# Kernel tuning notes

Measured on AMD Instinct MI355X. Metric: run time of the kernel, lower is better.

Reference implementation:

```python
"""One inference step (DEPTH layers) of a hybrid decoder with parallel head groups.

Each layer: adaLN-modulated sandwich-RMSNorm around (a) a token-mixing sub-layer whose
mixing width D_MODEL is split into two head groups fed by ONE combined input projection:
  * retention group (RetNet, 8 heads, multi-scale decay, rotary, chunkwise-recurrent)
  * chunked spatial-gating group (gMLP SGU, 8 channel groups, causal 128x128 W_s per group)
whose outputs are concatenated and sent through ONE output projection; and (b) a dense
squared-ReLU MLP. Same weights serve a prompt group and a sample group.

Inputs:
  x_prompt  (BATCH, SEQ, D_MODEL)          positions 0..SEQ-1
  x_sample  (DEC_BATCH, DEC_SEQ, D_MODEL)  positions PAST_LEN..PAST_LEN+DEC_SEQ-1
  state_ret (DEPTH, DEC_BATCH, RET_HEADS, RET_DK, RET_DV) retention state after PAST_LEN tokens
  c_prompt  (BATCH, D_MODEL), c_sample (DEC_BATCH, D_MODEL) conditioning vectors
  weights with a leading DEPTH axis.
Outputs (tuple):
  y_prompt          (BATCH, SEQ, D_MODEL)
  y_sample          (DEC_BATCH, DEC_SEQ, D_MODEL)
  state_ret_prompt  (DEPTH, BATCH, RET_HEADS, RET_DK, RET_DV)     retention state after SEQ tokens
  state_ret_sample  (DEPTH, DEC_BATCH, RET_HEADS, RET_DK, RET_DV) retention state after PAST_LEN+DEC_SEQ tokens
  sgu_v_sample      (DEPTH, DEC_BATCH, DEC_SEQ, SGU_WIDTH)        normalised v rows of the new 128-chunk
"""
import jax, jax.numpy as jnp
from jax import lax
import numpy as np

D_MODEL = 2048
BATCH = 4
SEQ = 2048
DEPTH = 1
DEC_BATCH = 128
DEC_SEQ = 8
PAST_LEN = 16384

RET_WIDTH = D_MODEL // 2
SGU_WIDTH = D_MODEL - RET_WIDTH
RET_HEADS = 8
RET_DK = RET_WIDTH // RET_HEADS
RET_DV = RET_WIDTH // RET_HEADS
SGU_GROUPS = 8
SGU_CH = SGU_WIDTH // SGU_GROUPS
CHUNK = 128
D_FF = 4 * D_MODEL
IN_WIDTH = 4 * RET_WIDTH + 2 * SGU_WIDTH
ROPE_THETA = 10000.0
EPS = 1e-6


def rmsnorm(x, g):
    xf = x.astype(jnp.float32)
    y = xf * lax.rsqrt(jnp.mean(xf * xf, axis=-1, keepdims=True) + EPS) * g.astype(jnp.float32)
    return y.astype(x.dtype)


def layernorm(x, g, b):
    xf = x.astype(jnp.float32)
    mu = jnp.mean(xf, axis=-1, keepdims=True)
    var = jnp.mean(jnp.square(xf - mu), axis=-1, keepdims=True)
    y = (xf - mu) * lax.rsqrt(var + EPS)
    if g is not None:
        y = y * g.astype(jnp.float32) + b.astype(jnp.float32)
    return y.astype(x.dtype)


def rotary(x, pos):
    d = x.shape[-1]
    inv = 1.0 / (ROPE_THETA ** (jnp.arange(0, d, 2, dtype=jnp.float32) / d))
    ang = pos.astype(jnp.float32)[:, None] * inv[None, :]
    cos = jnp.cos(ang)[None, :, None, :]
    sin = jnp.sin(ang)[None, :, None, :]
    xf = x.astype(jnp.float32)
    x1, x2 = xf[..., : d // 2], xf[..., d // 2:]
    return jnp.concatenate([x1 * cos - x2 * sin, x1 * sin + x2 * cos], axis=-1)


def retention(q, k, v, s0, clen):
    """Chunkwise-recurrent retention, exact per-token causal.
    q, k: (B, L, H, DK) f32; v: (B, L, H, DV); s0: (B, H, DK, DV) f32.
    o_n = q_n S_n with S_n = gamma S_{n-1} + k_n^T v_n."""
    B, L, H, _ = q.shape
    n = L // clen

    def chunks(t):
        return t.astype(jnp.float32).reshape(B, n, clen, H, t.shape[-1]).transpose(1, 0, 3, 2, 4)

    qc, kc, vc = chunks(q), chunks(k), chunks(v)
    lg = jnp.log(1.0 - jnp.power(2.0, -5.0 - jnp.arange(H, dtype=jnp.float32)))
    idx = jnp.arange(clen, dtype=jnp.float32)
    diff = idx[:, None] - idx[None, :]
    dmask = jnp.where(diff[None] >= 0, jnp.exp(jnp.maximum(diff, 0.0)[None] * lg[:, None, None]), 0.0)
    cross = jnp.exp((idx + 1.0)[None, :] * lg[:, None])
    sdec = jnp.exp((clen - 1.0 - idx)[None, :] * lg[:, None])
    cdec = jnp.exp(clen * lg)

    def step(S, inp):
        qb, kb, vb = inp
        scores = jnp.einsum('bhnd,bhmd->bhnm', qb, kb) * dmask[None]
        o = jnp.einsum('bhnm,bhme->bhne', scores, vb) \
            + jnp.einsum('bhnd,bhde->bhne', qb, S) * cross[None, :, :, None]
        S_new = S * cdec[None, :, None, None] \
            + jnp.einsum('bhmd,bhme->bhde', kb * sdec[None, :, :, None], vb)
        return S_new, o

    S, o = lax.scan(step, s0.astype(jnp.float32), (qc, kc, vc))
    o = o.transpose(1, 0, 3, 2, 4).reshape(B, L, H, vc.shape[-1])
    return o, S


def spatial_gate(vn, w_s, b_s, clen):
    """gMLP spatial gating inside 128-aligned chunks, causal (lower-triangular W_s).
    vn: (B, L, SGU_WIDTH); w_s: (G, CHUNK, CHUNK); b_s: (G, CHUNK)."""
    B, L, _ = vn.shape
    n = L // clen
    vr = vn.reshape(B, n, clen, SGU_GROUPS, SGU_CH)
    tri = jnp.tril(jnp.ones((clen, clen), dtype=w_s.dtype))
    w = w_s[:, :clen, :clen] * tri[None]
    s = jnp.einsum('gts,bnsgc->bntgc', w, vr) + b_s[:, :clen].T[None, None, :, :, None]
    return s.reshape(B, L, SGU_WIDTH)


def hybrid_layer(x, c, pos, s0, w_ada, b_ada, g_pre_mix, g_post_mix, g_pre_ffn, g_post_ffn,
                 w_in, w_s, b_s, ln_g, ln_b, w_o, w_ff1, w_ff2):
    B, L, _ = x.shape
    dt = x.dtype
    mod = (jax.nn.silu(c.astype(jnp.float32)) @ w_ada.astype(jnp.float32) + b_ada.astype(jnp.float32)).astype(dt)
    sh1, sc1, gt1, sh2, sc2, gt2 = jnp.split(mod[:, None, :], 6, axis=-1)

    h = rmsnorm(x, g_pre_mix) * (1 + sc1) + sh1
    z = h @ w_in
    q, k, v, g, u, vs = jnp.split(z, np.cumsum([RET_WIDTH] * 4 + [SGU_WIDTH])[:].tolist(), axis=-1)
    q = rotary(q.reshape(B, L, RET_HEADS, RET_DK), pos)
    k = rotary(k.reshape(B, L, RET_HEADS, RET_DK), pos) * (RET_DK ** -0.5)
    v = v.reshape(B, L, RET_HEADS, RET_DV)
    clen = min(CHUNK, L)
    o, S = retention(q, k, v, s0, clen)
    o = layernorm(o, None, None).astype(dt).reshape(B, L, RET_WIDTH)
    ret_out = jax.nn.silu(g) * o

    u = jax.nn.gelu(u)
    vn = layernorm(jax.nn.gelu(vs), ln_g, ln_b)
    sgu_out = u * spatial_gate(vn, w_s, b_s, clen)

    m = jnp.concatenate([ret_out, sgu_out], axis=-1) @ w_o
    x = x + gt1 * rmsnorm(m, g_post_mix)

    h2 = rmsnorm(x, g_pre_ffn) * (1 + sc2) + sh2
    f = jnp.square(jax.nn.relu(h2 @ w_ff1)) @ w_ff2
    x = x + gt2 * rmsnorm(f, g_post_ffn)
    return x, S, vn


def setup_inputs(seed: int = 0) -> dict:
    key = jax.random.key(seed)
    ks = jax.random.split(key, 24)
    f32 = jnp.float32
    nrm = lambda k, shape, s: jax.random.normal(k, shape, f32) * s
    return {
        "x_prompt": nrm(ks[0], (BATCH, SEQ, D_MODEL), 1.0),
        "x_sample": nrm(ks[1], (DEC_BATCH, DEC_SEQ, D_MODEL), 1.0),
        "state_ret": nrm(ks[2], (DEPTH, DEC_BATCH, RET_HEADS, RET_DK, RET_DV), 0.1),
        "c_prompt": nrm(ks[3], (BATCH, D_MODEL), 1.0),
        "c_sample": nrm(ks[4], (DEC_BATCH, D_MODEL), 1.0),
        "w_ada": nrm(ks[5], (DEPTH, D_MODEL, 6 * D_MODEL), D_MODEL ** -0.5),
        "b_ada": nrm(ks[6], (DEPTH, 6 * D_MODEL), 0.02),
        "g_pre_mix": 1.0 + nrm(ks[7], (DEPTH, D_MODEL), 0.02),
        "g_post_mix": 1.0 + nrm(ks[8], (DEPTH, D_MODEL), 0.02),
        "g_pre_ffn": 1.0 + nrm(ks[9], (DEPTH, D_MODEL), 0.02),
        "g_post_ffn": 1.0 + nrm(ks[10], (DEPTH, D_MODEL), 0.02),
        "w_in": nrm(ks[11], (DEPTH, D_MODEL, IN_WIDTH), D_MODEL ** -0.5),
        "w_s": nrm(ks[12], (DEPTH, SGU_GROUPS, CHUNK, CHUNK), 0.5 * CHUNK ** -0.5),
        "b_s": 1.0 + nrm(ks[13], (DEPTH, SGU_GROUPS, CHUNK), 0.02),
        "ln_g": 1.0 + nrm(ks[14], (DEPTH, SGU_WIDTH), 0.02),
        "ln_b": nrm(ks[15], (DEPTH, SGU_WIDTH), 0.02),
        "w_o": nrm(ks[16], (DEPTH, RET_WIDTH + SGU_WIDTH, D_MODEL), (RET_WIDTH + SGU_WIDTH) ** -0.5),
        "w_ff1": nrm(ks[17], (DEPTH, D_MODEL, D_FF), D_MODEL ** -0.5),
        "w_ff2": nrm(ks[18], (DEPTH, D_FF, D_MODEL), D_FF ** -0.5),
    }


def reference(x_prompt, x_sample, state_ret, c_prompt, c_sample, w_ada, b_ada, g_pre_mix,
              g_post_mix, g_pre_ffn, g_post_ffn, w_in, w_s, b_s, ln_g, ln_b, w_o, w_ff1, w_ff2):
    pos_prompt = jnp.arange(SEQ, dtype=jnp.int32)
    pos_sample = PAST_LEN + jnp.arange(DEC_SEQ, dtype=jnp.int32)
    yp, ys = x_prompt, x_sample
    sp_list, ss_list, vs_list = [], [], []
    for l in range(DEPTH):
        w = (w_ada[l], b_ada[l], g_pre_mix[l], g_post_mix[l], g_pre_ffn[l], g_post_ffn[l],
             w_in[l], w_s[l], b_s[l], ln_g[l], ln_b[l], w_o[l], w_ff1[l], w_ff2[l])
        s0_prompt = jnp.zeros((BATCH, RET_HEADS, RET_DK, RET_DV), jnp.float32)
        yp, sp, _ = hybrid_layer(yp, c_prompt, pos_prompt, s0_prompt, *w)
        ys, ss, vn_s = hybrid_layer(ys, c_sample, pos_sample, state_ret[l], *w)
        sp_list.append(sp)
        ss_list.append(ss)
        vs_list.append(vn_s)
    state_ret_prompt = jnp.stack(sp_list)
    state_ret_sample = jnp.stack(ss_list)
    sgu_v_sample = jnp.stack(vs_list)
    return (yp, ys, state_ret_prompt, state_ret_sample, sgu_v_sample)
```

## Files before the change

kernel.hip:

```cpp
#include <hip/hip_runtime.h>
#include <hip/hip_cooperative_groups.h>
#include <cstdio>
#include <cstdint>
namespace cg = cooperative_groups;

#ifndef MK_MULTI
#define MK_MULTI 0
#endif

#define LAS __attribute__((address_space(3)))
typedef unsigned short bf16;
typedef unsigned v4u __attribute__((ext_vector_type(4)));
typedef unsigned v2u __attribute__((ext_vector_type(2)));
typedef float f32x4 __attribute__((ext_vector_type(4)));
typedef float f32x2 __attribute__((ext_vector_type(2)));
typedef short bf16x8 __attribute__((ext_vector_type(8)));
typedef short s16x4 __attribute__((ext_vector_type(4)));

namespace pg8 {
typedef unsigned short bf16_t;
typedef unsigned u32x4 __attribute__((ext_vector_type(4)));
constexpr int BM = 256, BK = 64, HALF = 128, HTB = HALF * BK * 2, STAGE_BYTES = 8 * HTB, NXCD = 8, WGM = 8;

__host__ __device__ __forceinline__ int lds_byte(int r, int c) { const int st = (r >> 4) * 2 + (c >> 5), rr = r & 15, cc = c & 31, ob = rr * 64 + cc * 2; return st * 1024 + (ob ^ (((ob >> 9) & 1) << 5)); }
__host__ __device__ __forceinline__ void stage_rc(int b, int& R, int& C) { const int st = b / 1024, sb = b % 1024, swz = sb ^ (((sb >> 9) & 1) << 5); R = (st >> 1) * 16 + swz / 64; C = (st & 1) * 32 + (swz % 64) / 2; }
__host__ __device__ __forceinline__ int perm32(int rho) { const int n = rho >> 4, i = rho & 15; return 8 * (i >> 2) + 4 * n + (i & 3); }

struct Unit { int pm, pn; };
struct Gemm { const bf16_t* A; const bf16_t* Bt; int M, N, K; };

struct StaticOrder {
    int nM, nN, nwg, G, c;
    __host__ __device__ void init(int M, int N, int G_, int c_) { nM = M / BM; nN = N / BM; nwg = nM * nN; G = G_; c = c_; }
    __host__ __device__ bool next(int i, Unit& u) const {
        const long L = (long)i * G + c; if (L >= nwg) return false;
        int wgid = (int)L; { const int q = nwg / NXCD, r = nwg % NXCD, xcd = wgid % NXCD, off = wgid / NXCD; wgid = (xcd < r ? xcd * (q + 1) : r * (q + 1) + (xcd - r) * q) + off; }
        const int nig = WGM * nN, gid = wgid / nig, fm = gid * WGM, gsz = (nM - fm) < WGM ? (nM - fm) : WGM;
        u.pm = fm + ((wgid % nig) % gsz); u.pn = (wgid % nig) / gsz; return true;
    }
    __device__ __forceinline__ void a_ready(const Unit&) const {}
    __device__ __forceinline__ void done(const Unit&) const {}
};

__device__ __forceinline__ unsigned cvt_pk_bf16(float lo, float hi) { unsigned r; asm volatile("v_cvt_pk_bf16_f32 %0, %1, %2" : "=v"(r) : "v"(lo), "v"(hi)); return r; }

__device__ __forceinline__ float sigmoidf_(float y) { return __builtin_amdgcn_rcpf(1.0f + __expf(-y)); }
__device__ __forceinline__ float silu_(float x) { return x * sigmoidf_(x); }
__device__ __forceinline__ float gelu_tanh_(float x) { return x * sigmoidf_(1.5957691216057308f * (x + 0.044715f * x * x * x)); }

template <int ACT> struct EpiBf16 {
    static constexpr bool PERM = true, AFTER_DRAIN = false;
    bf16_t* O; int ldc;
    __device__ __forceinline__ float act(float v, int sec) const {
        if (ACT == 1) { if (sec == 3) return silu_(v); if (sec >= 4) return gelu_tanh_(v); return v; }
        if (ACT == 2) { const float r = v > 0.f ? v : 0.f; return r * r; }
        return v;
    }
    __device__ __forceinline__ void operator()(const f32x4 (&acc)[2][2][4][2], const Unit& u, int wr, int wc, int fr, int fq) const {
        const int row0 = u.pm * BM + wr * 64 + fr; const int colt = u.pn * BM; const int sec = colt >> 10;
        const int col0 = colt + wc * 32 + 8 * fq;
#pragma unroll
        for (int ai = 0; ai < 2; ++ai)
#pragma unroll
            for (int m = 0; m < 4; ++m) { bf16_t* rowp = O + (size_t)(row0 + ai * HALF + m * 16) * ldc + col0;
#pragma unroll
                for (int bj = 0; bj < 2; ++bj) { f32x4 v0 = acc[ai][bj][m][0], v1 = acc[ai][bj][m][1];
                    if (ACT != 0) {
#pragma unroll
                        for (int e = 0; e < 4; ++e) { v0[e] = act(v0[e], sec); v1[e] = act(v1[e], sec); } }
                    u32x4 w; w.x = cvt_pk_bf16(v0[0], v0[1]); w.y = cvt_pk_bf16(v0[2], v0[3]); w.z = cvt_pk_bf16(v1[0], v1[1]); w.w = cvt_pk_bf16(v1[2], v1[3]);
                    *(u32x4*)(rowp + bj * HALF) = w; } }
    }
};

template <class Epi, class Sched, bool ALIGN_EPI = false, bool SP2 = false>
__device__ __forceinline__ void gemm_phase(LAS unsigned char* lds, const Gemm g, const Sched& S, const Epi& E) {
    const int tid = threadIdx.x, wid = __builtin_amdgcn_readfirstlane(tid >> 6), lane = tid & 63, wr = wid >> 2, wc = wid & 3, fr = lane & 15, fq = lane >> 4;
    const int K = g.K, nt = K / BK;
    unsigned voffA[2], voffB[2];
#pragma unroll
    for (int i = 0; i < 2; ++i) { int R, C; stage_rc(tid * 16 + i * 8192, R, C); const int Rb = Epi::PERM ? ((R & ~31) + perm32(R & 31)) : R;
        voffA[i] = (unsigned)(R * K + C) * 2u; voffB[i] = (unsigned)(Rb * K + C) * 2u; }
    const size_t kstep = (size_t)(BK * 2);
    const size_t hstep = (size_t)HALF * K * 2;
    const size_t tstep = 2 * hstep;
    const unsigned ldsw = (unsigned)wid * 1024u;
    const int aoff = lds_byte(wr * 64 + fr, fq * 8), boff = lds_byte(wc * 32 + fr, fq * 8);
#define PG8_SA(b, h) (((b) * 2 + (h)) * HTB)
#define PG8_SB(b, h) ((4 + (b) * 2 + (h)) * HTB)
#define PG8_STAGE(bufoff, gbase, voff) do { _Pragma("unroll") for (int _i = 0; _i < 2; ++_i) \
        __builtin_amdgcn_global_load_lds((const unsigned*)((const char*)(gbase) + (voff)[_i]), (LAS unsigned*)(lds + (bufoff) + ldsw + _i * 8192), 16, 0, 0); } while (0)
#define PG8_LDA(dst, b, h) do { _Pragma("unroll") for (int m = 0; m < 4; ++m) _Pragma("unroll") for (int k = 0; k < 2; ++k) dst[m][k] = *(const LAS bf16x8*)(lds + PG8_SA(b, h) + aoff + m * 2048 + k * 1024); } while (0)
#define PG8_LDB(dst, b, h) do { _Pragma("unroll") for (int n = 0; n < 2; ++n) _Pragma("unroll") for (int k = 0; k < 2; ++k) dst[n][k] = *(const LAS bf16x8*)(lds + PG8_SB(b, h) + boff + n * 2048 + k * 1024); } while (0)
#define PG8_MMA(ai, bj, At, Bt) do { __builtin_amdgcn_s_setprio(1); _Pragma("unroll") for (int m = 0; m < 4; ++m) _Pragma("unroll") for (int n = 0; n < 2; ++n) _Pragma("unroll") for (int k = 0; k < 2; ++k) \
        acc[ai][bj][m][n] = __builtin_amdgcn_mfma_f32_16x16x32_bf16(Bt[n][k], At[m][k], acc[ai][bj][m][n], 0, 0, 0); __builtin_amdgcn_s_setprio(0); } while (0)
#define PG8_WAIT_V(n) asm volatile("s_waitcnt vmcnt(" #n ")" ::: "memory")
#define PG8_WAIT_L(n) asm volatile("s_waitcnt lgkmcnt(" #n ")" ::: "memory")
#define PG8_BAR __builtin_amdgcn_s_barrier()
#define PG8_SCHED __builtin_amdgcn_sched_barrier(0)
    Unit cur, nxt; int ui = 0;
    if (!S.next(0, cur)) return;
    f32x4 acc[2][2][4][2];
#pragma unroll
    for (int a = 0; a < 2; ++a)
#pragma unroll
        for (int b = 0; b < 2; ++b)
#pragma unroll
            for (int m = 0; m < 4; ++m)
#pragma unroll
                for (int n = 0; n < 2; ++n) acc[a][b][m][n] = (f32x4){0.f, 0.f, 0.f, 0.f};
    bf16x8 At[4][2], B0[2][2], B1[2][2];
    const char* cA = (const char*)g.A + (size_t)cur.pm * tstep; const char* cB = (const char*)g.Bt + (size_t)cur.pn * tstep;
    S.a_ready(cur);
    if constexpr (SP2) {
        PG8_STAGE(PG8_SB(0, 0), cB, voffB); PG8_STAGE(PG8_SB(0, 1), cB + hstep, voffB); PG8_STAGE(PG8_SA(0, 0), cA, voffA); PG8_STAGE(PG8_SA(0, 1), cA + hstep, voffA);
        if (wr == 1) PG8_BAR;
        PG8_WAIT_V(2); PG8_BAR;
        PG8_STAGE(PG8_SB(1, 0), cB + kstep, voffB); PG8_STAGE(PG8_SA(1, 0), cA + kstep, voffA); PG8_STAGE(PG8_SB(1, 1), cB + hstep + kstep, voffB);
        PG8_WAIT_V(6); PG8_BAR;
    } else {
        PG8_STAGE(PG8_SB(0, 0), cB, voffB); PG8_STAGE(PG8_SA(0, 0), cA, voffA); PG8_STAGE(PG8_SB(0, 1), cB + hstep, voffB); PG8_STAGE(PG8_SA(0, 1), cA + hstep, voffA);
        if (wr == 1) PG8_BAR;
        PG8_WAIT_V(4); PG8_BAR;
        PG8_STAGE(PG8_SB(1, 0), cB + kstep, voffB); PG8_STAGE(PG8_SA(1, 0), cA + kstep, voffA); PG8_STAGE(PG8_SB(1, 1), cB + hstep + kstep, voffB);
        PG8_WAIT_V(6); PG8_BAR;
    }
    for (;;) {
        const bool has_next = S.next(ui + 1, nxt);
        const char* nA = has_next ? (const char*)g.A + (size_t)nxt.pm * tstep : cA; const char* nB = has_next ? (const char*)g.Bt + (size_t)nxt.pn * tstep : cB;
        for (int t = 0; t < nt; t += 2) {
            const bool last = (t == nt - 2);
            const char* a1 = cA + (size_t)(t + 1) * kstep;
            const char* a2 = last ? nA : cA + (size_t)(t + 2) * kstep; const char* b2 = last ? nB : cB + (size_t)(t + 2) * kstep;
            const char* a3 = a2 + kstep; const char* b3 = b2 + kstep;
            if (last && has_next) S.a_ready(nxt);
            if constexpr (SP2) {
            PG8_LDB(B0, 0, 0); PG8_LDB(B1, 0, 1); PG8_SCHED; PG8_LDA(At, 0, 0); PG8_STAGE(PG8_SA(1, 1), a1 + hstep, voffA);
            PG8_WAIT_V(8); PG8_WAIT_L(0); PG8_BAR; PG8_MMA(0, 0, At, B0); PG8_MMA(0, 1, At, B1); PG8_BAR; PG8_SCHED;
            PG8_LDA(At, 0, 1); PG8_STAGE(PG8_SB(0, 0), b2, voffB); PG8_STAGE(PG8_SB(0, 1), b2 + hstep, voffB); PG8_STAGE(PG8_SA(0, 0), a2, voffA);
            PG8_WAIT_V(8); PG8_WAIT_L(0); PG8_BAR; PG8_MMA(1, 0, At, B0); PG8_MMA(1, 1, At, B1); PG8_BAR; PG8_SCHED;
            PG8_LDB(B0, 1, 0); PG8_LDB(B1, 1, 1); PG8_SCHED; PG8_LDA(At, 1, 0); PG8_STAGE(PG8_SA(0, 1), a2 + hstep, voffA);
            PG8_WAIT_V(8); PG8_WAIT_L(0); PG8_BAR; PG8_MMA(0, 0, At, B0); PG8_MMA(0, 1, At, B1); PG8_BAR; PG8_SCHED;
            PG8_LDA(At, 1, 1); PG8_STAGE(PG8_SB(1, 0), b3, voffB); PG8_STAGE(PG8_SB(1, 1), b3 + hstep, voffB); PG8_STAGE(PG8_SA(1, 0), a3, voffA);
            PG8_WAIT_V(8); PG8_WAIT_L(0); PG8_BAR; PG8_MMA(1, 0, At, B0); PG8_MMA(1, 1, At, B1); PG8_BAR; PG8_SCHED;
            } else {
            PG8_LDB(B0, 0, 0); PG8_SCHED; PG8_LDA(At, 0, 0); PG8_STAGE(PG8_SA(1, 1), a1 + hstep, voffA);
            PG8_WAIT_L(8); PG8_BAR; PG8_WAIT_L(0); PG8_MMA(0, 0, At, B0); PG8_BAR; PG8_SCHED;
            PG8_LDB(B1, 0, 1); PG8_STAGE(PG8_SB(0, 0), b2, voffB);
            PG8_BAR; PG8_WAIT_L(0); PG8_MMA(0, 1, At, B1); PG8_BAR;
            PG8_LDA(At, 0, 1); PG8_STAGE(PG8_SA(0, 0), a2, voffA);
            PG8_BAR; PG8_WAIT_L(0); PG8_MMA(1, 0, At, B0); PG8_BAR; PG8_SCHED;
            PG8_STAGE(PG8_SB(0, 1), b2 + hstep, voffB);
            PG8_WAIT_V(6); PG8_BAR; PG8_MMA(1, 1, At, B1); PG8_BAR;
            PG8_LDB(B0, 1, 0); PG8_SCHED; PG8_LDA(At, 1, 0); PG8_STAGE(PG8_SA(0, 1), a2 + hstep, voffA);
            PG8_WAIT_L(8); PG8_BAR; PG8_WAIT_L(0); PG8_MMA(0, 0, At, B0); PG8_BAR; PG8_SCHED;
            PG8_LDB(B1, 1, 1); PG8_STAGE(PG8_SB(1, 0), b3, voffB);
            PG8_BAR; PG8_WAIT_L(0); PG8_MMA(0, 1, At, B1); PG8_BAR;
            PG8_LDA(At, 1, 1); PG8_STAGE(PG8_SA(1, 0), a3, voffA);
            PG8_BAR; PG8_WAIT_L(0); PG8_MMA(1, 0, At, B0); PG8_BAR; PG8_SCHED;
            PG8_STAGE(PG8_SB(1, 1), b3 + hstep, voffB);
            PG8_WAIT_V(6); PG8_BAR; PG8_MMA(1, 1, At, B1); PG8_BAR;
            }
        }
        if constexpr (ALIGN_EPI) { if (wr == 0) PG8_BAR; }
        if constexpr (!Epi::AFTER_DRAIN) { E(acc, cur, wr, wc, fr, fq); S.done(cur); }
        if (!has_next) break;
#pragma unroll
        for (int a = 0; a < 2; ++a)
#pragma unroll
            for (int b = 0; b < 2; ++b)
#pragma unroll
                for (int m = 0; m < 4; ++m)
#pragma unroll
                    for (int n = 0; n < 2; ++n) acc[a][b][m][n] = (f32x4){0.f, 0.f, 0.f, 0.f};
        cur = nxt; cA = nA; cB = nB; ++ui;
        if constexpr (ALIGN_EPI) { if (wr == 1) PG8_BAR; }
    }
    PG8_WAIT_V(0);
    if constexpr (!ALIGN_EPI) { if (wr == 0) PG8_BAR; }
    PG8_BAR;
#undef PG8_SA
#undef PG8_SB
#undef PG8_STAGE
#undef PG8_LDA
#undef PG8_LDB
#undef PG8_MMA
#undef PG8_WAIT_V
#undef PG8_WAIT_L
#undef PG8_BAR
#undef PG8_SCHED
}
}

constexpr int NWAVES = 8, NTHREADS = 512;
constexpr int D = 2048, MP = 8192, MS = 1024, M = MP + MS, LP = 2048, LS = 8, BP = 4, BS = 128;
constexpr int INW = 6144, DFF = 8192, NH = 8, DK = 128, SGW = 1024, NMOD = 6 * D, NMODROWS = BP + BS;
constexpr int NCH = LP / 128;
constexpr int PAST = 16384;
constexpr float EPS = 1e-6f;
constexpr int ZQ = 0, ZK = 1024, ZV = 2048, ZG = 3072, ZU = 4096, ZVS = 5120;
constexpr size_t OUT_Y = 0, OUT_SP = (size_t)M * D, OUT_SS = OUT_SP + (size_t)BP * NH * DK * DK, OUT_VN = OUT_SS + (size_t)BS * NH * DK * DK;
constexpr size_t MiB = 1u << 20;
constexpr size_t WS_WIN = 1 * MiB, WS_WO = 25 * MiB, WS_W1 = 33 * MiB, WS_W2 = 65 * MiB, WS_MOD = 97 * MiB, WS_ROPE = 104 * MiB;
constexpr size_t WS_H = 106 * MiB, WS_CAT = 142 * MiB, WS_MB = 178 * MiB, WS_VN = 214 * MiB, WS_Z = 230 * MiB, WS_KV = 338 * MiB, WS_SPV = 370 * MiB;
constexpr size_t WS_F1 = 230 * MiB, WS_END = 386 * MiB;
static_assert(WS_F1 + (size_t)M * DFF * 2 <= WS_END, "f1 overlay");
static_assert(WS_Z + (size_t)M * INW * 2 <= WS_KV, "z");
constexpr int LDS_BYTES = 147456;
constexpr int RS = 272, TILE_B = 128 * RS;
static_assert(4 * TILE_B <= LDS_BYTES, "tiles");

struct Args { const float* in[19]; float* out; unsigned char* ws; int ph_lo, ph_hi; };

__device__ __forceinline__ unsigned pk2(float lo, float hi) { return pg8::cvt_pk_bf16(lo, hi); }
__device__ __forceinline__ float bf_lo(unsigned u) { return __uint_as_float(u << 16); }
__device__ __forceinline__ float bf_hi(unsigned u) { return __uint_as_float(u & 0xffff0000u); }
__device__ __forceinline__ float bf1(bf16 b) { return __uint_as_float(((unsigned)b) << 16); }
__device__ __forceinline__ bf16 f2bf(float f) { return (bf16)(pk2(f, 0.f) & 0xffffu); }
__device__ __forceinline__ float wave_sum(float v) {
#pragma unroll
    for (int o = 1; o < 64; o <<= 1) v += __shfl_xor(v, o);
    return v;
}
__device__ __forceinline__ float sum16(float v) { v += __shfl_xor(v, 1); v += __shfl_xor(v, 2); v += __shfl_xor(v, 4); v += __shfl_xor(v, 8); return v; }
__device__ __forceinline__ float log2gamma(int h) { return log2f(1.0f - exp2f(-5.0f - (float)h)); }
__device__ __forceinline__ int modrow(int m) { return m < MP ? (m >> 11) : BP + ((m - MP) >> 3); }

__device__ __forceinline__ bf16x8 ld_row(LAS unsigned char* tile, int r0, int k0, int lane) {
    return *(const LAS bf16x8*)(tile + (r0 + (lane & 15)) * RS + (k0 + 8 * (lane >> 4)) * 2);
}
__device__ __forceinline__ unsigned tr_base(LAS unsigned char* tile, int c0, int lane) {
    const int g = lane >> 4, i = lane & 15, q = i >> 2, p = i & 3;
    return (unsigned)(uintptr_t)(tile + (8 * g + q) * RS + (c0 + 4 * p) * 2);
}
__device__ __forceinline__ bf16x8 ld_tr(unsigned base, const int OFF) {
    s16x4 lo, hi;
    asm volatile("ds_read_b64_tr_b16 %0, %2 offset:%3\n\tds_read_b64_tr_b16 %1, %2 offset:%4\n\ts_waitcnt lgkmcnt(0)" : "=&v"(lo), "=&v"(hi) : "v"(base), "n"(OFF), "n"(OFF + 4 * RS) : "memory");
    return __builtin_shufflevector(lo, hi, 0, 1, 2, 3, 4, 5, 6, 7);
}
static_assert(4 * RS == 1088, "tr offset");
#define MFMA16(a, b, c) __builtin_amdgcn_mfma_f32_16x16x32_bf16((a), (b), (c), 0, 0, 0)

__device__ __forceinline__ void stage_copy(LAS unsigned char* tile, const bf16* src, size_t stride, int tid) {
#pragma unroll
    for (int it = 0; it < 4; ++it) { const int idx = tid + NTHREADS * it, r = idx >> 4, ch = idx & 15;
        *(LAS v4u*)(tile + r * RS + 16 * ch) = *(const v4u*)(src + (size_t)r * stride + 8 * ch); }
}
template <bool SDEC>
__device__ __forceinline__ void stage_rot(LAS unsigned char* tile, const bf16* src  , const float* rope  , float scale, float l2g, int tid) {
#pragma unroll
    for (int it = 0; it < 2; ++it) {
        const int idx = tid + NTHREADS * it, r = idx >> 3, ch = idx & 7;
        const bf16* s = src + (size_t)r * INW + 8 * ch;
        const v4u x1 = *(const v4u*)s, x2 = *(const v4u*)(s + 64);
        const f32x4* cs = (const f32x4*)(rope + ((size_t)r * 64 + 8 * ch) * 2);
        const float rs = SDEC ? scale * exp2f((float)(127 - r) * l2g) : scale;
        v4u o1, o2;
#pragma unroll
        for (int e = 0; e < 4; ++e) {
            const f32x4 c = cs[e];
            const float a0 = bf_lo(x1[e]), a1 = bf_hi(x1[e]), b0 = bf_lo(x2[e]), b1 = bf_hi(x2[e]);
            o1[e] = pk2((a0 * c[0] - b0 * c[1]) * rs, (a1 * c[2] - b1 * c[3]) * rs);
            o2[e] = pk2((a0 * c[1] + b0 * c[0]) * rs, (a1 * c[3] + b1 * c[2]) * rs);
        }
        *(LAS v4u*)(tile + r * RS + 16 * ch) = o1;
        *(LAS v4u*)(tile + r * RS + 128 + 16 * ch) = o2;
    }
}

__device__ __forceinline__ void p0_transpose_item(const float* W, int K, int N, bf16* WT, LAS float* scr, int item, int lane) {
    const int nblk = N / 32, kb = item / nblk, nb = item % nblk, k0 = 64 * kb, n0 = 32 * nb;
#pragma unroll 8
    for (int i = 0; i < 32; ++i) { const int kk = 2 * i + (lane >> 5); scr[kk * 33 + (lane & 31)] = W[(size_t)(k0 + kk) * N + n0 + (lane & 31)]; }
    asm volatile("s_waitcnt lgkmcnt(0)" ::: "memory");
    const int c = lane & 7;
#pragma unroll
    for (int j = 0; j < 4; ++j) { const int n = (lane >> 3) + 8 * j; const LAS float* s = scr + (8 * c) * 33 + n;
        v4u o; o.x = pk2(s[0 * 33], s[1 * 33]); o.y = pk2(s[2 * 33], s[3 * 33]); o.z = pk2(s[4 * 33], s[5 * 33]); o.w = pk2(s[6 * 33], s[7 * 33]);
        *(v4u*)(WT + (size_t)(n0 + n) * K + k0 + 8 * c) = o; }
    asm volatile("s_waitcnt lgkmcnt(0)" ::: "memory");
}

__device__ __forceinline__ void p0_mod_slab(const Args& a, LAS unsigned char* lds, int slab, int tid, int wave, int lane) {
    const float* cp = a.in[3]; const float* cs = a.in[4]; const float* wada = a.in[5]; const float* bada = a.in[6];
    float* mod = (float*)(a.ws + WS_MOD);
    LAS float* red = (LAS float*)(lds + 67584);
    const int n0 = slab * 64, j = lane & 15, kq = lane >> 4;
    f32x4 acc[9][4];
#pragma unroll
    for (int mt = 0; mt < 9; ++mt)
#pragma unroll
        for (int jj = 0; jj < 4; ++jj) acc[mt][jj] = (f32x4){0.f, 0.f, 0.f, 0.f};
    for (int ks = 0; ks < 8; ++ks) {
        const int k0 = 256 * wave + 32 * ks + 8 * kq;
        f32x4 wv[8];
#pragma unroll
        for (int i = 0; i < 8; ++i) wv[i] = *(const f32x4*)(wada + (size_t)(k0 + i) * NMOD + n0 + 4 * j);
        bf16x8 bop[4];
#pragma unroll
        for (int jj = 0; jj < 4; ++jj) { v4u w; w.x = pk2(wv[0][jj], wv[1][jj]); w.y = pk2(wv[2][jj], wv[3][jj]); w.z = pk2(wv[4][jj], wv[5][jj]); w.w = pk2(wv[6][jj], wv[7][jj]); bop[jj] = __builtin_bit_cast(bf16x8, w); }
#pragma unroll
        for (int mt = 0; mt < 9; ++mt) {
            int r = 16 * mt + j; r = r < NMODROWS ? r : NMODROWS - 1;
            const float* crow = r < BP ? cp + (size_t)r * D : cs + (size_t)(r - BP) * D;
            const f32x4 c0 = *(const f32x4*)(crow + k0), c1 = *(const f32x4*)(crow + k0 + 4);
            v4u w; w.x = pk2(pg8::silu_(c0[0]), pg8::silu_(c0[1])); w.y = pk2(pg8::silu_(c0[2]), pg8::silu_(c0[3]));
// ... 6 lines not shown
    for (int w = 0; w < 8; ++w) {
        if (wave == w) {
#pragma unroll
            for (int mt = 0; mt < 9; ++mt)
#pragma unroll
                for (int r = 0; r < 4; ++r) {
                    LAS f32x4* p = (LAS f32x4*)(red + (16 * mt + 4 * kq + r) * 64 + 4 * j);
                    f32x4 v = (f32x4){acc[mt][0][r], acc[mt][1][r], acc[mt][2][r], acc[mt][3][r]};
                    if (w) v += *p;
                    *p = v;
                }
        }
        __syncthreads();
    }
    for (int idx = tid; idx < NMODROWS * 64; idx += NTHREADS) { const int row = idx >> 6, col = idx & 63; mod[(size_t)row * NMOD + n0 + col] = red[idx] + bada[n0 + col]; }
    __syncthreads();
}

__device__ __forceinline__ void p0_prologue(const Args& a, LAS unsigned char* lds, int G, int bid, int tid, int wave, int lane) {
    for (int slab = bid; slab < NMOD / 64; slab += G) p0_mod_slab(a, lds, slab, tid, wave, lane);
    {
        float* rope = (float*)(a.ws + WS_ROPE);
        for (int idx = bid * NTHREADS + tid; idx < (LP + LS) * 64; idx += G * NTHREADS) {
            const int p = idx >> 6, jf = idx & 63; const int pos = p < LP ? p : PAST + (p - LP);
            const double inv = exp2(-(double)jf * (13.287712379549449 / 64.0));
            const double ang = (double)pos * inv;
            const double n = rint(ang * 0.15915494309189535);
            double r = fma(-n, 6.283185307179586, ang); r = fma(-n, 2.4492935982947064e-16, r);
            rope[2 * idx] = (float)cos(r); rope[2 * idx + 1] = (float)sin(r);
        }
    }
    LAS float* scr = (LAS float*)(lds + wave * 8448);
    const int gw = bid * NWAVES + wave, NGW = G * NWAVES;
    constexpr int I_IN = (D / 64) * (INW / 32), I_O = (D / 64) * (D / 32), I_1 = (D / 64) * (DFF / 32), I_2 = (DFF / 64) * (D / 32);
    for (int it = gw; it < I_IN + I_O + I_1 + I_2; it += NGW) {
        int r = it;
        if (r < I_IN) { p0_transpose_item(a.in[11], D, INW, (bf16*)(a.ws + WS_WIN), scr, r, lane); continue; } r -= I_IN;
        if (r < I_O) { p0_transpose_item(a.in[16], D, D, (bf16*)(a.ws + WS_WO), scr, r, lane); continue; } r -= I_O;
        if (r < I_1) { p0_transpose_item(a.in[17], D, DFF, (bf16*)(a.ws + WS_W1), scr, r, lane); continue; } r -= I_1;
        p0_transpose_item(a.in[18], DFF, D, (bf16*)(a.ws + WS_W2), scr, r, lane);
    }
}

__device__ __forceinline__ const float* xrow(const Args& a, int m) { return m < MP ? a.in[0] + (size_t)m * D : a.in[1] + (size_t)(m - MP) * D; }

__device__ __forceinline__ void p1_rows(const Args& a, int G, int bid, int wave, int lane) {
    const float* mod = (const float*)(a.ws + WS_MOD); const float* g = a.in[7]; bf16* H = (bf16*)(a.ws + WS_H);
    for (int m = bid * NWAVES + wave; m < M; m += G * NWAVES) {
        const f32x4* xr = (const f32x4*)xrow(a, m) + lane; const float* md = mod + (size_t)modrow(m) * NMOD;
        f32x4 v[8]; float ss = 0.f;
#pragma unroll
        for (int j = 0; j < 8; ++j) { v[j] = xr[64 * j]; ss += (v[j][0] * v[j][0] + v[j][1] * v[j][1]) + (v[j][2] * v[j][2] + v[j][3] * v[j][3]); }
        const float rstd = 1.0f / sqrtf(wave_sum(ss) * (1.0f / D) + EPS);
#pragma unroll
        for (int j = 0; j < 8; ++j) { const int col = 4 * (lane + 64 * j);
            const f32x4 gg = *(const f32x4*)(g + col), sh = *(const f32x4*)(md + col), sc = *(const f32x4*)(md + D + col);
            const f32x4 o = v[j] * rstd * gg * (sc + 1.0f) + sh;
            v2u w; w.x = pk2(o[0], o[1]); w.y = pk2(o[2], o[3]); *(v2u*)(H + (size_t)m * D + col) = w; }
    }
}
__device__ __forceinline__ void p7_rows(const Args& a, int G, int bid, int wave, int lane) {
    const float* mod = (const float*)(a.ws + WS_MOD); const float* gpost = a.in[8]; const float* gpre = a.in[9];
    bf16* H = (bf16*)(a.ws + WS_H); const bf16* MB = (const bf16*)(a.ws + WS_MB);
    for (int m = bid * NWAVES + wave; m < M; m += G * NWAVES) {
        const f32x4* xr = (const f32x4*)xrow(a, m) + lane; const float* md = mod + (size_t)modrow(m) * NMOD;
        const v2u* mr = (const v2u*)(MB + (size_t)m * D) + lane;
        f32x4 v[8]; float ss = 0.f;
#pragma unroll
        for (int j = 0; j < 8; ++j) { const v2u w = mr[64 * j]; v[j] = (f32x4){bf_lo(w.x), bf_hi(w.x), bf_lo(w.y), bf_hi(w.y)}; ss += (v[j][0] * v[j][0] + v[j][1] * v[j][1]) + (v[j][2] * v[j][2] + v[j][3] * v[j][3]); }
        const float rstd = 1.0f / sqrtf(wave_sum(ss) * (1.0f / D) + EPS);
        float s2 = 0.f;
#pragma unroll
        for (int j = 0; j < 8; ++j) { const int col = 4 * (lane + 64 * j);
            const f32x4 gg = *(const f32x4*)(gpost + col), gt = *(const f32x4*)(md + 2 * D + col);
            const f32x4 x1 = xr[64 * j] + gt * (v[j] * rstd * gg);
            v[j] = x1; s2 += (x1[0] * x1[0] + x1[1] * x1[1]) + (x1[2] * x1[2] + x1[3] * x1[3]);
            *(f32x4*)(a.out + OUT_Y + (size_t)m * D + col) = x1; }
        const float rstd2 = 1.0f / sqrtf(wave_sum(s2) * (1.0f / D) + EPS);
#pragma unroll
        for (int j = 0; j < 8; ++j) { const int col = 4 * (lane + 64 * j);
            const f32x4 gg = *(const f32x4*)(gpre + col), sh = *(const f32x4*)(md + 3 * D + col), sc = *(const f32x4*)(md + 4 * D + col);
            const f32x4 o = v[j] * rstd2 * gg * (sc + 1.0f) + sh;
            v2u w; w.x = pk2(o[0], o[1]); w.y = pk2(o[2], o[3]); *(v2u*)(H + (size_t)m * D + col) = w; }
    }
}
__device__ __forceinline__ void p10_rows(const Args& a, int G, int bid, int wave, int lane) {
    const float* mod = (const float*)(a.ws + WS_MOD); const float* gpost = a.in[10]; const bf16* MB = (const bf16*)(a.ws + WS_MB);
    for (int m = bid * NWAVES + wave; m < M; m += G * NWAVES) {
        f32x4* yr = (f32x4*)(a.out + OUT_Y + (size_t)m * D) + lane; const float* md = mod + (size_t)modrow(m) * NMOD;
        const v2u* mr = (const v2u*)(MB + (size_t)m * D) + lane;
        f32x4 v[8]; float ss = 0.f;
#pragma unroll
        for (int j = 0; j < 8; ++j) { const v2u w = mr[64 * j]; v[j] = (f32x4){bf_lo(w.x), bf_hi(w.x), bf_lo(w.y), bf_hi(w.y)}; ss += (v[j][0] * v[j][0] + v[j][1] * v[j][1]) + (v[j][2] * v[j][2] + v[j][3] * v[j][3]); }
        const float rstd = 1.0f / sqrtf(wave_sum(ss) * (1.0f / D) + EPS);
#pragma unroll
        for (int j = 0; j < 8; ++j) { const int col = 4 * (lane + 64 * j);
            const f32x4 gg = *(const f32x4*)(gpost + col), gt = *(const f32x4*)(md + 5 * D + col);
            yr[64 * j] = yr[64 * j] + gt * (v[j] * rstd * gg); }
    }
}

__device__ __forceinline__ void vn_row(const bf16* zrow, const float* lng, const float* lnb, int lane, float (&o)[2][8]) {
    float s = 0.f;
#pragma unroll
    for (int jj = 0; jj < 2; ++jj) { const v4u w = *(const v4u*)(zrow + ZVS + 8 * (lane + 64 * jj));
#pragma unroll
        for (int e = 0; e < 4; ++e) { o[jj][2 * e] = bf_lo(w[e]); o[jj][2 * e + 1] = bf_hi(w[e]); s += o[jj][2 * e] + o[jj][2 * e + 1]; } }
    const float mean = wave_sum(s) * (1.0f / SGW); float q = 0.f;
#pragma unroll
    for (int jj = 0; jj < 2; ++jj)
#pragma unroll
        for (int e = 0; e < 8; ++e) { o[jj][e] -= mean; q += o[jj][e] * o[jj][e]; }
    const float rstd = 1.0f / sqrtf(wave_sum(q) * (1.0f / SGW) + EPS);
#pragma unroll
    for (int jj = 0; jj < 2; ++jj) { const int col = 8 * (lane + 64 * jj);
#pragma unroll
        for (int e = 0; e < 8; ++e) o[jj][e] = o[jj][e] * rstd * lng[col + e] + lnb[col + e]; }
}

__device__ __forceinline__ void p3_phase(const Args& a, LAS unsigned char* lds, int G, int bid, int tid, int wave, int lane) {
    const bf16* Z = (const bf16*)(a.ws + WS_Z); const float* rope = (const float*)(a.ws + WS_ROPE);
    float* KV = (float*)(a.ws + WS_KV); bf16* CAT = (bf16*)(a.ws + WS_CAT); bf16* VN = (bf16*)(a.ws + WS_VN);
    const float* lng = a.in[14]; const float* lnb = a.in[15];
    const int j = lane & 15, rq = lane >> 4;
    LAS unsigned char* t0 = lds; LAS unsigned char* t1 = lds + TILE_B;
    constexpr int NT_KV = BP * NH * NCH, NT_SB = BS, NT_SR = BS * NH / 4;
// ... 209 lines not shown
            for (int r = 0; r < 4; ++r) { const int t = 16 * wave + 4 * rq + r; const float bias = bs_[t];
#pragma unroll
                for (int nt = 0; nt < 8; ++nt) *(LAS bf16*)(t0 + t * RS + (16 * nt + j) * 2) = f2bf(acc[nt][r] + bias); }
            asm volatile("s_waitcnt lgkmcnt(0)" ::: "memory");
#pragma unroll
            for (int it = 0; it < 4; ++it) { const int idx = lane + 64 * it, rr = idx >> 4, ch = idx & 15; const size_t row = row0 + 16 * wave + rr;
                const v4u sv = *(const LAS v4u*)(t0 + (16 * wave + rr) * RS + 16 * ch); const v4u u = *(const v4u*)(Z + row * INW + ZU + g * 128 + 8 * ch); v4u w;
#pragma unroll
                for (int e = 0; e < 4; ++e) w[e] = pk2(bf_lo(sv[e]) * bf_lo(u[e]), bf_hi(sv[e]) * bf_hi(u[e]));
                *(v4u*)(CAT + row * D + SGW + g * 128 + 8 * ch) = w; }
            __syncthreads();
        }
    }
}

constexpr int NPHASE = 11;
__global__ void __launch_bounds__(NTHREADS, 2) fwd_megakernel(Args a) {
    extern __shared__ __attribute__((aligned(16))) unsigned char lds_raw[];
    LAS unsigned char* lds = (LAS unsigned char*)lds_raw;
    cg::grid_group grid = cg::this_grid();
    const int tid = threadIdx.x, lane = tid & 63, wave = __builtin_amdgcn_readfirstlane(tid >> 6);
    const int G = gridDim.x, bid = blockIdx.x;
    const int lo = a.ph_lo, hi = a.ph_hi;
#ifndef PHMASK
#define PHMASK 0x7ff
#endif
#define IN(k) (((PHMASK >> (k)) & 1) && lo <= (k) && (k) < hi)
#define SEAM(k) do { if (IN(k) && IN((k) + 1)) grid.sync(); } while (0)
    unsigned char* ws = a.ws;
    if (IN(0)) p0_prologue(a, lds, G, bid, tid, wave, lane);
    SEAM(0);
    if (IN(1)) p1_rows(a, G, bid, wave, lane);
    SEAM(1);
    if (IN(2)) { pg8::Gemm g{(const bf16*)(ws + WS_H), (const bf16*)(ws + WS_WIN), M, INW, D}; pg8::StaticOrder S; S.init(M, INW, G, bid);
        pg8::EpiBf16<1> E{(bf16*)(ws + WS_Z), INW}; pg8::gemm_phase<pg8::EpiBf16<1>, pg8::StaticOrder, true, true>(lds, g, S, E); }
    SEAM(2);
    if (IN(3)) p3_phase(a, lds, G, bid, tid, wave, lane);
    SEAM(3);
    if (IN(4)) p4_scan(a, G, bid, tid);
    SEAM(4);
    if (IN(5)) p5_phase(a, lds, G, bid, tid, wave, lane);
    SEAM(5);
    if (IN(6)) { pg8::Gemm g{(const bf16*)(ws + WS_CAT), (const bf16*)(ws + WS_WO), M, D, D}; pg8::StaticOrder S; S.init(M, D, G, bid);
        pg8::EpiBf16<0> E{(bf16*)(ws + WS_MB), D}; pg8::gemm_phase<pg8::EpiBf16<0>, pg8::StaticOrder, true, true>(lds, g, S, E); }
    SEAM(6);
    if (IN(7)) p7_rows(a, G, bid, wave, lane);
    SEAM(7);
    if (IN(8)) { pg8::Gemm g{(const bf16*)(ws + WS_H), (const bf16*)(ws + WS_W1), M, DFF, D}; pg8::StaticOrder S; S.init(M, DFF, G, bid);
        pg8::EpiBf16<2> E{(bf16*)(ws + WS_F1), DFF}; pg8::gemm_phase<pg8::EpiBf16<2>, pg8::StaticOrder, true, true>(lds, g, S, E); }
    SEAM(8);
    if (IN(9)) { pg8::Gemm g{(const bf16*)(ws + WS_F1), (const bf16*)(ws + WS_W2), M, D, DFF}; pg8::StaticOrder S; S.init(M, D, G, bid);
        pg8::EpiBf16<0> E{(bf16*)(ws + WS_MB), D}; pg8::gemm_phase<pg8::EpiBf16<0>, pg8::StaticOrder, true, true>(lds, g, S, E); }
    SEAM(9);
    if (IN(10)) p10_rows(a, G, bid, wave, lane);
#undef IN
#undef SEAM
}

extern "C" void kernel_launch(void* const* d_in, const int* in_sizes, int n_in, void* d_out, int out_size, void* d_ws, size_t ws_size, hipStream_t stream) {
    static int grid = 0;
    if (grid == 0) {
        if (n_in != 19 || ws_size < WS_END) { fprintf(stderr, "kernel_launch: unexpected n_in %d / ws_size %zu\n", n_in, ws_size); grid = -1; return; }
        int dev = 0, cus = 0, per_cu = 0;
        hipGetDevice(&dev); hipDeviceGetAttribute(&cus, hipDeviceAttributeMultiprocessorCount, dev);
        if (hipFuncSetAttribute((const void*)fwd_megakernel, hipFuncAttributeMaxDynamicSharedMemorySize, LDS_BYTES) != hipSuccess) { fprintf(stderr, "kernel_launch: hipFuncSetAttribute failed\n"); grid = -1; return; }
        if (hipOccupancyMaxActiveBlocksPerMultiprocessor(&per_cu, (const void*)fwd_megakernel, NTHREADS, LDS_BYTES) != hipSuccess || per_cu < 1) { fprintf(stderr, "kernel_launch: occupancy query says %d\n", per_cu); per_cu = 1; }
        (void)hipGetLastError();
        grid = cus;
        fprintf(stderr, "kernel_launch: cus %d per_cu %d grid %d\n", cus, per_cu, grid);
    }
    if (grid < 0) return;
    Args a{};
    for (int i = 0; i < 19; ++i) a.in[i] = (const float*)d_in[i];
    a.out = (float*)d_out; a.ws = (unsigned char*)d_ws;
#if MK_MULTI
    for (int p = 0; p < NPHASE; ++p) { a.ph_lo = p; a.ph_hi = p + 1; void* args[] = {&a};
        hipError_t e = hipLaunchCooperativeKernel((const void*)fwd_megakernel, dim3(grid), dim3(NTHREADS), args, LDS_BYTES, stream);
        if (e != hipSuccess) { fprintf(stderr, "launch %d failed: %s\n", p, hipGetErrorString(e)); break; } }
#else
    a.ph_lo = 0; a.ph_hi = NPHASE; void* args[] = {&a};
    hipError_t e = hipLaunchCooperativeKernel((const void*)fwd_megakernel, dim3(grid), dim3(NTHREADS), args, LDS_BYTES, stream);
    if (e != hipSuccess) fprintf(stderr, "cooperative launch failed: %s (grid %d)\n", hipGetErrorString(e), grid);
#endif
}
```

Baseline: 1.521 ms.

## Split-K the output and FFN-down GEMMs and defer weight transposes into idle tail

The out-projection GEMM is split into two K halves and the FFN-down GEMM into four, each partial written to a separate bf16 buffer, and the following row kernels sum the partials. This multiplies the tile count to fill the cooperative grid better and cut wave-quantisation tails. Transposes of the Wo/W1/W2 weights move out of the prologue into the tail of the input-projection GEMM phase, running on blocks left idle by the remainder tiles. The change also register-buffers the transpose loads, and it costs extra memory traffic and bf16 rounding of the partial sums.

```diff
diff --git a/kernel.hip b/kernel.hip
--- a/kernel.hip
+++ b/kernel.hip
@@ -27,7 +27,7 @@
 __host__ __device__ __forceinline__ int perm32(int rho) { const int n = rho >> 4, i = rho & 15; return 8 * (i >> 2) + 4 * n + (i & 3); }
 
 struct Unit { int pm, pn; };
-struct Gemm { const bf16_t* A; const bf16_t* Bt; int M, N, K; };
+struct Gemm { const bf16_t* A; const bf16_t* Bt; int M, N, K, ld, nNr; };
 
 struct StaticOrder {
     int nM, nN, nwg, G, c;
@@ -50,19 +50,19 @@
 
 template <int ACT> struct EpiBf16 {
     static constexpr bool PERM = true, AFTER_DRAIN = false;
-    bf16_t* O; int ldc;
+    bf16_t* O; int ldc; int nNr; size_t st1, st2, st3;
     __device__ __forceinline__ float act(float v, int sec) const {
         if (ACT == 1) { if (sec == 3) return silu_(v); if (sec >= 4) return gelu_tanh_(v); return v; }
         if (ACT == 2) { const float r = v > 0.f ? v : 0.f; return r * r; }
         return v;
     }
     __device__ __forceinline__ void operator()(const f32x4 (&acc)[2][2][4][2], const Unit& u, int wr, int wc, int fr, int fq) const {
-        const int row0 = u.pm * BM + wr * 64 + fr; const int colt = u.pn * BM; const int sec = colt >> 10;
-        const int col0 = colt + wc * 32 + 8 * fq;
+        const int kq = u.pn / nNr; const int row0 = u.pm * BM + wr * 64 + fr; const int colt = (u.pn - kq * nNr) * BM; const int sec = colt >> 10;
+        const int col0 = colt + wc * 32 + 8 * fq; bf16_t* Ob = O + (kq == 0 ? (size_t)0 : kq == 1 ? st1 : kq == 2 ? st2 : st3);
 #pragma unroll
         for (int ai = 0; ai < 2; ++ai)
 #pragma unroll
-            for (int m = 0; m < 4; ++m) { bf16_t* rowp = O + (size_t)(row0 + ai * HALF + m * 16) * ldc + col0;
+            for (int m = 0; m < 4; ++m) { bf16_t* rowp = Ob + (size_t)(row0 + ai * HALF + m * 16) * ldc + col0;
 #pragma unroll
                 for (int bj = 0; bj < 2; ++bj) { f32x4 v0 = acc[ai][bj][m][0], v1 = acc[ai][bj][m][1];
                     if (ACT != 0) {
@@ -80,9 +80,9 @@
     unsigned voffA[2], voffB[2];
 #pragma unroll
     for (int i = 0; i < 2; ++i) { int R, C; stage_rc(tid * 16 + i * 8192, R, C); const int Rb = Epi::PERM ? ((R & ~31) + perm32(R & 31)) : R;
-        voffA[i] = (unsigned)(R * K + C) * 2u; voffB[i] = (unsigned)(Rb * K + C) * 2u; }
+        voffA[i] = (unsigned)(R * g.ld + C) * 2u; voffB[i] = (unsigned)(Rb * g.ld + C) * 2u; }
     const size_t kstep = (size_t)(BK * 2);
-    const size_t hstep = (size_t)HALF * K * 2;
+    const size_t hstep = (size_t)HALF * g.ld * 2;
     const size_t tstep = 2 * hstep;
     const unsigned ldsw = (unsigned)wid * 1024u;
     const int aoff = lds_byte(wr * 64 + fr, fq * 8), boff = lds_byte(wc * 32 + fr, fq * 8);
@@ -110,7 +110,9 @@
 #pragma unroll
                 for (int n = 0; n < 2; ++n) acc[a][b][m][n] = (f32x4){0.f, 0.f, 0.f, 0.f};
     bf16x8 At[4][2], B0[2][2], B1[2][2];
-    const char* cA = (const char*)g.A + (size_t)cur.pm * tstep; const char* cB = (const char*)g.Bt + (size_t)cur.pn * tstep;
+    #define PG8_UA(u) ((const char*)g.A + (size_t)(u).pm * tstep + (size_t)((u).pn / g.nNr) * K * 2)
+#define PG8_UB(u) ((const char*)g.Bt + (size_t)((u).pn % g.nNr) * tstep + (size_t)((u).pn / g.nNr) * K * 2)
+    const char* cA = PG8_UA(cur); const char* cB = PG8_UB(cur);
     S.a_ready(cur);
     if constexpr (SP2) {
         PG8_STAGE(PG8_SB(0, 0), cB, voffB); PG8_STAGE(PG8_SB(0, 1), cB + hstep, voffB); PG8_STAGE(PG8_SA(0, 0), cA, voffA); PG8_STAGE(PG8_SA(0, 1), cA + hstep, voffA);
@@ -127,7 +129,7 @@
     }
     for (;;) {
         const bool has_next = S.next(ui + 1, nxt);
-        const char* nA = has_next ? (const char*)g.A + (size_t)nxt.pm * tstep : cA; const char* nB = has_next ? (const char*)g.Bt + (size_t)nxt.pn * tstep : cB;
+        const char* nA = has_next ? PG8_UA(nxt) : cA; const char* nB = has_next ? PG8_UB(nxt) : cB;
         for (int t = 0; t < nt; t += 2) {
             const bool last = (t == nt - 2);
             const char* a1 = cA + (size_t)(t + 1) * kstep;
@@ -179,6 +181,8 @@
     PG8_WAIT_V(0);
     if constexpr (!ALIGN_EPI) { if (wr == 0) PG8_BAR; }
     PG8_BAR;
+#undef PG8_UA
+#undef PG8_UB
 #undef PG8_SA
 #undef PG8_SB
 #undef PG8_STAGE
@@ -203,8 +207,8 @@
 constexpr size_t MiB = 1u << 20;
 constexpr size_t WS_WIN = 1 * MiB, WS_WO = 25 * MiB, WS_W1 = 33 * MiB, WS_W2 = 65 * MiB, WS_MOD = 97 * MiB, WS_ROPE = 104 * MiB;
 constexpr size_t WS_H = 106 * MiB, WS_CAT = 142 * MiB, WS_MB = 178 * MiB, WS_VN = 214 * MiB, WS_Z = 230 * MiB, WS_KV = 338 * MiB, WS_SPV = 370 * MiB;
-constexpr size_t WS_F1 = 230 * MiB, WS_END = 386 * MiB;
-static_assert(WS_F1 + (size_t)M * DFF * 2 <= WS_END, "f1 overlay");
+constexpr size_t WS_F1 = 230 * MiB, WS_P3 = 386 * MiB, WS_END = 422 * MiB;
+static_assert(WS_F1 + (size_t)M * DFF * 2 <= WS_P3, "f1 overlay");
 static_assert(WS_Z + (size_t)M * INW * 2 <= WS_KV, "z");
 constexpr int LDS_BYTES = 147456;
 constexpr int RS = 272, TILE_B = 128 * RS;
@@ -270,8 +274,11 @@
 
 __device__ __forceinline__ void p0_transpose_item(const float* W, int K, int N, bf16* WT, LAS float* scr, int item, int lane) {
     const int nblk = N / 32, kb = item / nblk, nb = item % nblk, k0 = 64 * kb, n0 = 32 * nb;
-#pragma unroll 8
-    for (int i = 0; i < 32; ++i) { const int kk = 2 * i + (lane >> 5); scr[kk * 33 + (lane & 31)] = W[(size_t)(k0 + kk) * N + n0 + (lane & 31)]; }
+    float tv[32];
+#pragma unroll
+    for (int i = 0; i < 32; ++i) tv[i] = W[(size_t)(k0 + 2 * i + (lane >> 5)) * N + n0 + (lane & 31)];
+#pragma unroll
+    for (int i = 0; i < 32; ++i) scr[(2 * i + (lane >> 5)) * 33 + (lane & 31)] = tv[i];
     asm volatile("s_waitcnt lgkmcnt(0)" ::: "memory");
     const int c = lane & 7;
 #pragma unroll
@@ -344,10 +351,15 @@
     }
     LAS float* scr = (LAS float*)(lds + wave * 8448);
     const int gw = bid * NWAVES + wave, NGW = G * NWAVES;
-    constexpr int I_IN = (D / 64) * (INW / 32), I_O = (D / 64) * (D / 32), I_1 = (D / 64) * (DFF / 32), I_2 = (DFF / 64) * (D / 32);
-    for (int it = gw; it < I_IN + I_O + I_1 + I_2; it += NGW) {
+    constexpr int I_IN = (D / 64) * (INW / 32);
+    for (int it = gw; it < I_IN; it += NGW) p0_transpose_item(a.in[11], D, INW, (bf16*)(a.ws + WS_WIN), scr, it, lane);
+}
+__device__ __forceinline__ void late_transposes(const Args& a, LAS unsigned char* lds, int nb, int ib, int wave, int lane) {
+    LAS float* scr = (LAS float*)(lds + wave * 8448);
+    const int gw = ib * NWAVES + wave, NGW = nb * NWAVES;
+    constexpr int I_O = (D / 64) * (D / 32), I_1 = (D / 64) * (DFF / 32), I_2 = (DFF / 64) * (D / 32);
+    for (int it = gw; it < I_O + I_1 + I_2; it += NGW) {
         int r = it;
-        if (r < I_IN) { p0_transpose_item(a.in[11], D, INW, (bf16*)(a.ws + WS_WIN), scr, r, lane); continue; } r -= I_IN;
         if (r < I_O) { p0_transpose_item(a.in[16], D, D, (bf16*)(a.ws + WS_WO), scr, r, lane); continue; } r -= I_O;
         if (r < I_1) { p0_transpose_item(a.in[17], D, DFF, (bf16*)(a.ws + WS_W1), scr, r, lane); continue; } r -= I_1;
         p0_transpose_item(a.in[18], DFF, D, (bf16*)(a.ws + WS_W2), scr, r, lane);
@@ -376,10 +388,10 @@
     bf16* H = (bf16*)(a.ws + WS_H); const bf16* MB = (const bf16*)(a.ws + WS_MB);
     for (int m = bid * NWAVES + wave; m < M; m += G * NWAVES) {
         const f32x4* xr = (const f32x4*)xrow(a, m) + lane; const float* md = mod + (size_t)modrow(m) * NMOD;
-        const v2u* mr = (const v2u*)(MB + (size_t)m * D) + lane;
+        const v2u* mr = (const v2u*)(MB + (size_t)m * D) + lane; const v2u* mr1 = (const v2u*)((const bf16*)(a.ws + WS_Z) + (size_t)m * D) + lane;
         f32x4 v[8]; float ss = 0.f;
 #pragma unroll
-        for (int j = 0; j < 8; ++j) { const v2u w = mr[64 * j]; v[j] = (f32x4){bf_lo(w.x), bf_hi(w.x), bf_lo(w.y), bf_hi(w.y)}; ss += (v[j][0] * v[j][0] + v[j][1] * v[j][1]) + (v[j][2] * v[j][2] + v[j][3] * v[j][3]); }
+        for (int j = 0; j < 8; ++j) { const v2u w = mr[64 * j], w1 = mr1[64 * j]; v[j] = (f32x4){bf_lo(w.x) + bf_lo(w1.x), bf_hi(w.x) + bf_hi(w1.x), bf_lo(w.y) + bf_lo(w1.y), bf_hi(w.y) + bf_hi(w1.y)}; ss += (v[j][0] * v[j][0] + v[j][1] * v[j][1]) + (v[j][2] * v[j][2] + v[j][3] * v[j][3]); }
         const float rstd = 1.0f / sqrtf(wave_sum(ss) * (1.0f / D) + EPS);
         float s2 = 0.f;
 #pragma unroll
@@ -400,10 +412,13 @@
     const float* mod = (const float*)(a.ws + WS_MOD); const float* gpost = a.in[10]; const bf16* MB = (const bf16*)(a.ws + WS_MB);
     for (int m = bid * NWAVES + wave; m < M; m += G * NWAVES) {
         f32x4* yr = (f32x4*)(a.out + OUT_Y + (size_t)m * D) + lane; const float* md = mod + (size_t)modrow(m) * NMOD;
-        const v2u* mr = (const v2u*)(MB + (size_t)m * D) + lane;
+        const v2u* mr = (const v2u*)(MB + (size_t)m * D) + lane; const v2u* mr1 = (const v2u*)((const bf16*)(a.ws + WS_CAT) + (size_t)m * D) + lane;
+        const v2u* mr2 = (const v2u*)((const bf16*)(a.ws + WS_H) + (size_t)m * D) + lane; const v2u* mr3 = (const v2u*)((const bf16*)(a.ws + WS_P3) + (size_t)m * D) + lane;
         f32x4 v[8]; float ss = 0.f;
 #pragma unroll
-        for (int j = 0; j < 8; ++j) { const v2u w = mr[64 * j]; v[j] = (f32x4){bf_lo(w.x), bf_hi(w.x), bf_lo(w.y), bf_hi(w.y)}; ss += (v[j][0] * v[j][0] + v[j][1] * v[j][1]) + (v[j][2] * v[j][2] + v[j][3] * v[j][3]); }
+        for (int j = 0; j < 8; ++j) { const v2u w = mr[64 * j], w1 = mr1[64 * j], w2 = mr2[64 * j], w3 = mr3[64 * j];
+            v[j] = (f32x4){(bf_lo(w.x) + bf_lo(w1.x)) + (bf_lo(w2.x) + bf_lo(w3.x)), (bf_hi(w.x) + bf_hi(w1.x)) + (bf_hi(w2.x) + bf_hi(w3.x)), (bf_lo(w.y) + bf_lo(w1.y)) + (bf_lo(w2.y) + bf_lo(w3.y)), (bf_hi(w.y) + bf_hi(w1.y)) + (bf_hi(w2.y) + bf_hi(w3.y))};
+            ss += (v[j][0] * v[j][0] + v[j][1] * v[j][1]) + (v[j][2] * v[j][2] + v[j][3] * v[j][3]); }
         const float rstd = 1.0f / sqrtf(wave_sum(ss) * (1.0f / D) + EPS);
 #pragma unroll
         for (int j = 0; j < 8; ++j) { const int col = 4 * (lane + 64 * j);
@@ -679,8 +694,10 @@
     SEAM(0);
     if (IN(1)) p1_rows(a, G, bid, wave, lane);
     SEAM(1);
-    if (IN(2)) { pg8::Gemm g{(const bf16*)(ws + WS_H), (const bf16*)(ws + WS_WIN), M, INW, D}; pg8::StaticOrder S; S.init(M, INW, G, bid);
-        pg8::EpiBf16<1> E{(bf16*)(ws + WS_Z), INW}; pg8::gemm_phase<pg8::EpiBf16<1>, pg8::StaticOrder, true, true>(lds, g, S, E); }
+    if (IN(2)) { pg8::Gemm g{(const bf16*)(ws + WS_H), (const bf16*)(ws + WS_WIN), M, INW, D, D, INW / 256}; pg8::StaticOrder S; S.init(M, INW, G, bid);
+        pg8::EpiBf16<1> E{(bf16*)(ws + WS_Z), INW, INW / 256, 0, 0, 0}; pg8::gemm_phase<pg8::EpiBf16<1>, pg8::StaticOrder, true, true>(lds, g, S, E);
+        const int nun = (M / 256) * (INW / 256), rem = nun % G;
+        if (rem == 0) late_transposes(a, lds, G, bid, wave, lane); else if (bid >= rem) late_transposes(a, lds, G - rem, bid - rem, wave, lane); }
     SEAM(2);
     if (IN(3)) p3_phase(a, lds, G, bid, tid, wave, lane);
     SEAM(3);
@@ -688,16 +705,16 @@
     SEAM(4);
     if (IN(5)) p5_phase(a, lds, G, bid, tid, wave, lane);
     SEAM(5);
-    if (IN(6)) { pg8::Gemm g{(const bf16*)(ws + WS_CAT), (const bf16*)(ws + WS_WO), M, D, D}; pg8::StaticOrder S; S.init(M, D, G, bid);
-        pg8::EpiBf16<0> E{(bf16*)(ws + WS_MB), D}; pg8::gemm_phase<pg8::EpiBf16<0>, pg8::StaticOrder, true, true>(lds, g, S, E); }
+    if (IN(6)) { pg8::Gemm g{(const bf16*)(ws + WS_CAT), (const bf16*)(ws + WS_WO), M, D, D / 2, D, D / 256}; pg8::StaticOrder S; S.init(M, 2 * D, G, bid);
+        pg8::EpiBf16<0> E{(bf16*)(ws + WS_MB), D, D / 256, (WS_Z - WS_MB) / 2, 0, 0}; pg8::gemm_phase<pg8::EpiBf16<0>, pg8::StaticOrder, true, true>(lds, g, S, E); }
     SEAM(6);
     if (IN(7)) p7_rows(a, G, bid, wave, lane);
     SEAM(7);
-    if (IN(8)) { pg8::Gemm g{(const bf16*)(ws + WS_H), (const bf16*)(ws + WS_W1), M, DFF, D}; pg8::StaticOrder S; S.init(M, DFF, G, bid);
-        pg8::EpiBf16<2> E{(bf16*)(ws + WS_F1), DFF}; pg8::gemm_phase<pg8::EpiBf16<2>, pg8::StaticOrder, true, true>(lds, g, S, E); }
+    if (IN(8)) { pg8::Gemm g{(const bf16*)(ws + WS_H), (const bf16*)(ws + WS_W1), M, DFF, D, D, DFF / 256}; pg8::StaticOrder S; S.init(M, DFF, G, bid);
+        pg8::EpiBf16<2> E{(bf16*)(ws + WS_F1), DFF, DFF / 256, 0, 0, 0}; pg8::gemm_phase<pg8::EpiBf16<2>, pg8::StaticOrder, true, true>(lds, g, S, E); }
     SEAM(8);
-    if (IN(9)) { pg8::Gemm g{(const bf16*)(ws + WS_F1), (const bf16*)(ws + WS_W2), M, D, DFF}; pg8::StaticOrder S; S.init(M, D, G, bid);
-        pg8::EpiBf16<0> E{(bf16*)(ws + WS_MB), D}; pg8::gemm_phase<pg8::EpiBf16<0>, pg8::StaticOrder, true, true>(lds, g, S, E); }
+    if (IN(9)) { pg8::Gemm g{(const bf16*)(ws + WS_F1), (const bf16*)(ws + WS_W2), M, D, DFF / 4, DFF, D / 256}; pg8::StaticOrder S; S.init(M, 4 * D, G, bid);
+        pg8::EpiBf16<0> E{(bf16*)(ws + WS_MB), D, D / 256, (size_t)0 - (WS_MB - WS_CAT) / 2, (size_t)0 - (WS_MB - WS_H) / 2, (WS_P3 - WS_MB) / 2}; pg8::gemm_phase<pg8::EpiBf16<0>, pg8::StaticOrder, true, true>(lds, g, S, E); }
     SEAM(9);
     if (IN(10)) p10_rows(a, G, bid, wave, lane);
 #undef IN
```

New measurement: 1.458 ms. 1.04x faster.
